# Kernel optimization log

Measured on AMD Instinct MI355X. Metric: run time of the kernel, lower is better.

## Reference

```python
"""Hybrid bidirectional encoder layer (Hymba-style parallel head groups).

One combined input projection feeds two token-mixer head groups that read the
same residual-stream input:
  A) grouped-query attention (8 query heads / 2 kv heads, head_dim 64) with
     per-head RMS-normalised q/k and 2-D axial rotary positions over a
     (ROWS x GRID_W) token grid, bidirectional, swept in 128-query blocks;
  B) bidirectional HGRN2 gated linear recurrence with state expansion
     (4 heads, 128x128 state per head), forget gate with learned per-layer
     lower bound, chunkwise form, forward + backward scans summed.
Each branch carries its own SiLU gate path (Mamba-style widening) from the
combined projection. Branch outputs are concatenated over head groups and
passed through one output projection. DeepNorm post-norm residual:
  x <- LayerNorm(alpha * x + sublayer(x)).

Inputs:  x (BATCH, SEQ, D_MODEL) float32 plus stacked per-layer weights.
Output:  (BATCH, SEQ, D_MODEL).
"""
import jax, jax.numpy as jnp
from jax import lax
import numpy as np

D_MODEL = 1024
BATCH = 8
SEQ = 4096
DEPTH = 1

GRID_W = 64
MIX_WIDTH = 1024
ATTN_WIDTH = 512
HEAD_DIM = 64
N_Q_HEADS = ATTN_WIDTH // HEAD_DIM
N_KV_HEADS = 2
KV_WIDTH = N_KV_HEADS * HEAD_DIM
AXIS_DIM = HEAD_DIM // 2
ROPE_THETA = 10000.0
Q_BLOCK = 128
HG_WIDTH = 512
HG_EXPAND = 128
HG_HEADS = HG_WIDTH // HG_EXPAND
HG_CHUNK = 64
RMS_EPS = 1e-6
LN_EPS = 1e-5
DEEPNORM_ALPHA = (2 * DEPTH) ** 0.25
DEEPNORM_BETA = (8 * DEPTH) ** -0.25
IN_SIZES = (ATTN_WIDTH, KV_WIDTH, KV_WIDTH, ATTN_WIDTH,
            HG_WIDTH, HG_WIDTH, HG_WIDTH, HG_WIDTH, HG_WIDTH)
IN_WIDTH = sum(IN_SIZES)


def rms_norm(x, w):
    xf = x.astype(jnp.float32)
    y = xf * lax.rsqrt(jnp.mean(xf * xf, axis=-1, keepdims=True) + RMS_EPS)
    return y * w.astype(jnp.float32)


def layer_norm(x, w, b):
    xf = x.astype(jnp.float32)
    mu = jnp.mean(xf, axis=-1, keepdims=True)
    xc = xf - mu
    var = jnp.mean(xc * xc, axis=-1, keepdims=True)
    return xc * lax.rsqrt(var + LN_EPS) * w.astype(jnp.float32) + b.astype(jnp.float32)


def axial_rope_tables(seq_len):
    rows = seq_len // GRID_W
    row = jnp.repeat(jnp.arange(rows, dtype=jnp.int32), GRID_W).astype(jnp.float32)
    col = jnp.tile(jnp.arange(GRID_W, dtype=jnp.int32), rows).astype(jnp.float32)
    inv = ROPE_THETA ** (-jnp.arange(0, AXIS_DIM, 2, dtype=jnp.float32) / AXIS_DIM)
    ang_r = row[:, None] * inv[None, :]
    ang_c = col[:, None] * inv[None, :]
    return jnp.cos(ang_r), jnp.sin(ang_r), jnp.cos(ang_c), jnp.sin(ang_c)


def _rotate(x, cos, sin):
    x1, x2 = jnp.split(x, 2, axis=-1)
    c = cos[:, None, :]
    s = sin[:, None, :]
    return jnp.concatenate([x1 * c - x2 * s, x2 * c + x1 * s], axis=-1)


def axial_rope(x, tabs):
    cos_r, sin_r, cos_c, sin_c = tabs
    x_row, x_col = jnp.split(x, 2, axis=-1)
    return jnp.concatenate([_rotate(x_row, cos_r, sin_r), _rotate(x_col, cos_c, sin_c)], axis=-1)


def block_attention(q, k, v):
    B, S = q.shape[0], q.shape[1]
    nb = S // Q_BLOCK
    G = N_Q_HEADS // N_KV_HEADS
    qb = q.reshape(B, nb, Q_BLOCK, N_KV_HEADS, G, HEAD_DIM).transpose(1, 0, 2, 3, 4, 5)
    scale = HEAD_DIM ** -0.5

    def one_block(qblk):
        s = jnp.einsum('bqhgd,bkhd->bhgqk', qblk, k).astype(jnp.float32) * scale
        p = jax.nn.softmax(s, axis=-1).astype(v.dtype)
        return jnp.einsum('bhgqk,bkhd->bqhgd', p, v)

    o = lax.map(one_block, qb)
    return o.transpose(1, 0, 2, 3, 4, 5).reshape(B, S, N_Q_HEADS * HEAD_DIM)


def hgrn2_chunk_scan(q, logf, i):
    B, T, H, K = q.shape
    V = i.shape[-1]
    N = T // HG_CHUNK
    q = q.reshape(B, N, HG_CHUNK, H, K)
    logf = logf.reshape(B, N, HG_CHUNK, H, K)
    i = i.reshape(B, N, HG_CHUNK, H, V)
    k = -jnp.expm1(logf)
    b = jnp.cumsum(logf, axis=2)
    b_last = b[:, :, -1:]
    b_mid = b[:, :, HG_CHUNK // 2:HG_CHUNK // 2 + 1]
    qm = q * jnp.exp(b - b_mid)
    km = k * jnp.exp(b_mid - b)
    A = jnp.einsum('bnthk,bnshk->bnhts', qm, km)
    tril = jnp.tril(jnp.ones((HG_CHUNK, HG_CHUNK), dtype=bool))
    A = jnp.where(tril, A, 0.0)
    o_intra = jnp.einsum('bnhts,bnshv->bnthv', A, i)
    U = jnp.einsum('bnshk,bnshv->bnhkv', k * jnp.exp(b_last - b), i)
    decay = jnp.exp(b_last[:, :, 0])

    def step(S, inp):
        d, u = inp
        return d[..., None] * S + u, S

    S0 = jnp.zeros((B, H, K, V), jnp.float32)
    _, S_prev = lax.scan(step, S0, (decay.swapaxes(0, 1), U.swapaxes(0, 1)))
    o_inter = jnp.einsum('bnthk,nbhkv->bnthv', q * jnp.exp(b), S_prev)
    return (o_intra + o_inter).reshape(B, T, H, V)


def hgrn2_bidirectional(q, i, z_fwd, z_bwd, lb):
    B, S = q.shape[0], q.shape[1]
    heads = lambda a: a.astype(jnp.float32).reshape(B, S, HG_HEADS, HG_EXPAND)
    qh = heads(jax.nn.silu(q.astype(jnp.float32))) * (HG_EXPAND ** -0.5)
    ih = heads(i)
    lbh = lb.reshape(2, HG_HEADS, HG_EXPAND)
    logf_f = jnp.log(lbh[0] + (1.0 - lbh[0]) * jax.nn.sigmoid(heads(z_fwd)))
    logf_b = jnp.log(lbh[1] + (1.0 - lbh[1]) * jax.nn.sigmoid(heads(z_bwd)))
    o_f = hgrn2_chunk_scan(qh, logf_f, ih)
    o_b = hgrn2_chunk_scan(qh[:, ::-1], logf_b[:, ::-1], ih[:, ::-1])[:, ::-1]
    return o_f + o_b


def setup_inputs(seed: int = 0) -> dict:
    key = jax.random.key(seed)
    ks = jax.random.split(key, 12)
    f32 = jnp.float32
    x = jax.random.normal(ks[0], (BATCH, SEQ, D_MODEL), f32)
    col_scale = jnp.concatenate([
        jnp.full((s,), DEEPNORM_BETA if idx in (2, 5) else 1.0, f32)
        for idx, s in enumerate(IN_SIZES)])
    w_in = jax.random.normal(ks[1], (DEPTH, D_MODEL, IN_WIDTH), f32) * (D_MODEL ** -0.5) * col_scale
    q_norm_w = 1.0 + 0.02 * jax.random.normal(ks[2], (DEPTH, HEAD_DIM), f32)
    k_norm_w = 1.0 + 0.02 * jax.random.normal(ks[3], (DEPTH, HEAD_DIM), f32)
    attn_norm_w = 1.0 + 0.02 * jax.random.normal(ks[4], (DEPTH, ATTN_WIDTH), f32)
    hg_lb_logits = 0.1 * jax.random.normal(ks[5], (2, DEPTH + 1, HG_WIDTH), f32)
    hg_norm_w = 1.0 + 0.02 * jax.random.normal(ks[6], (DEPTH, HG_EXPAND), f32)
    w_out = jax.random.normal(ks[7], (DEPTH, MIX_WIDTH, D_MODEL), f32) * (MIX_WIDTH ** -0.5) * DEEPNORM_BETA
    ln_w = 1.0 + 0.02 * jax.random.normal(ks[8], (DEPTH, D_MODEL), f32)
    ln_b = 0.02 * jax.random.normal(ks[9], (DEPTH, D_MODEL), f32)
    return {"x": x, "w_in": w_in, "q_norm_w": q_norm_w, "k_norm_w": k_norm_w,
            "attn_norm_w": attn_norm_w, "hg_lb_logits": hg_lb_logits, "hg_norm_w": hg_norm_w,
            "w_out": w_out, "ln_w": ln_w, "ln_b": ln_b}


def reference(x, w_in, q_norm_w, k_norm_w, attn_norm_w, hg_lb_logits, hg_norm_w, w_out, ln_w, ln_b):
    B, S = x.shape[0], x.shape[1]
    dt = x.dtype
    tabs = axial_rope_tables(S)
    lb_all = jnp.cumsum(jax.nn.softmax(hg_lb_logits.astype(jnp.float32), axis=1), axis=1)
    splits = [int(v) for v in np.cumsum(IN_SIZES)[:-1]]
    for l in range(DEPTH):
        proj = jnp.einsum('bsd,de->bse', x, w_in[l])
        aq, ak, av, ag, hq, hi, hff, hfb, hg = jnp.split(proj, splits, axis=-1)
        q = rms_norm(aq.reshape(B, S, N_Q_HEADS, HEAD_DIM), q_norm_w[l])
        k = rms_norm(ak.reshape(B, S, N_KV_HEADS, HEAD_DIM), k_norm_w[l])
        q = axial_rope(q, tabs).astype(dt)
        k = axial_rope(k, tabs).astype(dt)
        v = av.reshape(B, S, N_KV_HEADS, HEAD_DIM)
        attn = block_attention(q, k, v)
        attn_branch = rms_norm(attn, attn_norm_w[l]) * jax.nn.silu(ag.astype(jnp.float32))
        o = hgrn2_bidirectional(hq, hi, hff, hfb, lb_all[:, l, :])
        o = rms_norm(o, hg_norm_w[l]).reshape(B, S, HG_WIDTH)
        hg_branch = o * jax.nn.silu(hg.astype(jnp.float32))
        mix = jnp.concatenate([attn_branch, hg_branch], axis=-1).astype(dt)
        y = jnp.einsum('bse,ed->bsd', mix, w_out[l])
        x = layer_norm(DEEPNORM_ALPHA * x + y, ln_w[l], ln_b[l]).astype(dt)
    return x
```

## Files before the change

### kernel.hip

```cpp
#include <hip/hip_runtime.h>
#include <hip/hip_cooperative_groups.h>
#include <stdint.h>
#include <stdio.h>

namespace cg = cooperative_groups;

#ifndef ONE_LAUNCH
#define ONE_LAUNCH 1
#endif
#ifndef PROBE_P0
#define PROBE_P0 0
#endif
#ifndef PROBE_MIX
#define PROBE_MIX 0
#endif
#ifndef PROBE_P1
#define PROBE_P1 0
#endif
#ifndef PROBE_HG
#define PROBE_HG 0
#endif
#ifndef PROBE_AT
#define PROBE_AT 0
#endif
// ... 96 lines not shown
        t[kk * 65 + nn] = v.x; t[kk * 65 + nn + 1] = v.y; t[kk * 65 + nn + 2] = v.z; t[kk * 65 + nn + 3] = v.w;
      }
      __syncthreads();
      const int n = tid >> 2, kc = (tid & 3) * 16;
      uint32_t o[8];
#pragma unroll
      for (int j = 0; j < 8; ++j) o[j] = pack2(t[(kc + 2 * j) * 65 + n], t[(kc + 2 * j + 1) * 65 + n]);
      uint4* d = (uint4*)(dst + (size_t)(nt * 64 + n) * 1024 + kt * 64 + kc);
      d[0] = make_uint4(o[0], o[1], o[2], o[3]);
      d[1] = make_uint4(o[4], o[5], o[6], o[7]);
    }
  }
  for (int i = bid * 256 + tid; i < 2048; i += nblk * 256) {
    if (i < 1024) {
      const int pos = i >> 4, j = i & 15;
      const float inv = powf(10000.f, -(float)(2 * j) / 32.f);
      const float ang = (float)pos * inv;
      p.rope[i] = make_float2(cosf(ang), sinf(ang));
    } else {
      const int ii = i - 1024, dir = ii >> 9, wcol = ii & 511;
      const float l0 = p.lb_logits[(dir * 2 + 0) * 512 + wcol], l1 = p.lb_logits[(dir * 2 + 1) * 512 + wcol];
      const float mx = fmaxf(l0, l1);
      const float e0 = expf(l0 - mx), e1 = expf(l1 - mx);
      p.lbv[ii] = e0 / (e0 + e1);
    }
  }
}

constexpr int GP = 72;
constexpr int EP = 136;
constexpr int EPF = 132;
constexpr int GEMM_LDS = 2 * 2 * 128 * GP * 2;

DI void gemm_mainloop(const u16* __restrict__ A, const u16* __restrict__ B, int n0, int m0, char* smem, f32x16 (&acc)[2][2]) {
  const int tid = threadIdx.x, lane = tid & 63, w = __builtin_amdgcn_readfirstlane(tid >> 6);
  const int wn = w & 1, wm = w >> 1;
  const int lc = tid & 7, lr = tid >> 3;
  u16* sm = (u16*)smem;
  const u16* gA = A + (size_t)(n0 + lr) * 1024 + lc * 8;
  const u16* gB = B + (size_t)(m0 + lr) * 1024 + lc * 8;
#pragma unroll
  for (int a = 0; a < 2; ++a)
#pragma unroll
    for (int b = 0; b < 2; ++b)
#pragma unroll
      for (int i = 0; i < 16; ++i) acc[a][b][i] = 0.f;
  u32x4 ra0[4], rb0[4], ra1[4], rb1[4];
#pragma unroll
  for (int j = 0; j < 4; ++j) { ra0[j] = *(const u32x4*)(gA + (size_t)j * 32 * 1024); rb0[j] = *(const u32x4*)(gB + (size_t)j * 32 * 1024); }
#pragma unroll
  for (int j = 0; j < 4; ++j) { ra1[j] = *(const u32x4*)(gA + (size_t)j * 32 * 1024 + 64); rb1[j] = *(const u32x4*)(gB + (size_t)j * 32 * 1024 + 64); }
  __syncthreads();
#pragma unroll
  for (int j = 0; j < 4; ++j) {
    *(u32x4*)(sm + (0 * 128 + lr + 32 * j) * GP + lc * 8) = ra0[j];
    *(u32x4*)(sm + (1 * 128 + lr + 32 * j) * GP + lc * 8) = rb0[j];
  }
  __syncthreads();
  const int fr = lane & 31, fh = lane >> 5;
  const u16* fa = sm + (wn * 64 + fr) * GP + fh * 8;
  const u16* fb = sm + (128 + wm * 64 + fr) * GP + fh * 8;
#define GEMM_COMPUTE(ST)                                                                          \
  _Pragma("unroll") for (int ks = 0; ks < 4; ++ks) {                                              \
    bf16x8 af[2], bfr[2];                                                                         \
    _Pragma("unroll") for (int a = 0; a < 2; ++a) af[a] = *(const bf16x8*)(fa + ((ST) * 256 + a * 32) * GP + ks * 16);   \
    _Pragma("unroll") for (int b = 0; b < 2; ++b) bfr[b] = *(const bf16x8*)(fb + ((ST) * 256 + b * 32) * GP + ks * 16);  \
    _Pragma("unroll") for (int a = 0; a < 2; ++a)                                                 \
      _Pragma("unroll") for (int b = 0; b < 2; ++b) acc[a][b] = MFMA32(af[a], bfr[b], acc[a][b]); \
  }
  for (int kt = 0; kt < 16; kt += 2) {
    if (kt + 2 < 16) {
#pragma unroll
      for (int j = 0; j < 4; ++j) {
        ra0[j] = *(const u32x4*)(gA + (size_t)j * 32 * 1024 + (kt + 2) * 64);
        rb0[j] = *(const u32x4*)(gB + (size_t)j * 32 * 1024 + (kt + 2) * 64);
      }
    }
    __builtin_amdgcn_sched_barrier(0);
    GEMM_COMPUTE(0)
#pragma unroll
    for (int j = 0; j < 4; ++j) {
      *(u32x4*)(sm + ((2 + 0) * 128 + lr + 32 * j) * GP + lc * 8) = ra1[j];
      *(u32x4*)(sm + ((2 + 1) * 128 + lr + 32 * j) * GP + lc * 8) = rb1[j];
    }
    __syncthreads();
    if (kt + 3 < 16) {
#pragma unroll
      for (int j = 0; j < 4; ++j) {
        ra1[j] = *(const u32x4*)(gA + (size_t)j * 32 * 1024 + (kt + 3) * 64);
        rb1[j] = *(const u32x4*)(gB + (size_t)j * 32 * 1024 + (kt + 3) * 64);
      }
    }
    __builtin_amdgcn_sched_barrier(0);
    GEMM_COMPUTE(1)
    if (kt + 2 < 16) {
#pragma unroll
      for (int j = 0; j < 4; ++j) {
        *(u32x4*)(sm + (0 * 128 + lr + 32 * j) * GP + lc * 8) = ra0[j];
        *(u32x4*)(sm + (1 * 128 + lr + 32 * j) * GP + lc * 8) = rb0[j];
      }
    }
    __syncthreads();
  }
#undef GEMM_COMPUTE
}

struct XMap { int xcc, rank, nloc; };
__device__ void phase1(const Params& p, char* smem, int bid, int nblk, const XMap xm) {
  const int lane = threadIdx.x & 63, w = threadIdx.x >> 6;
  const int wn = w & 1, wm = w >> 1;
  const int r0 = lane & 31, h0 = lane >> 5;
  const int ntiles = xm.xcc >= 0 ? 960 : (MTOK / 128) * 30;
  for (int tile0 = xm.xcc >= 0 ? xm.rank : bid; tile0 < ntiles * (1 + PROBE_P1); tile0 += xm.xcc >= 0 ? xm.nloc : nblk) {
    const int tile = tile0 >= ntiles ? tile0 - ntiles : tile0;
    int mt, nt;
    if (xm.xcc >= 0) {
      int ml;
      if (tile < 768) { const int g = tile >> 8, rem = tile & 255, c = rem >> 6, q = rem & 63; ml = c * 8 + (q >> 3); nt = g * 8 + (q & 7); }
      else { const int t2 = tile - 768, c = t2 / 48, q = t2 % 48; ml = c * 8 + q / 6; nt = 24 + q % 6; }
      mt = xm.xcc * 32 + ml;
    } else { mt = tile / 30; nt = tile % 30; }
    f32x16 acc[2][2];
    gemm_mainloop(p.winT, p.xb, nt * 128, mt * 128, smem, acc);
    int r = r0, h = h0;
    asm volatile("" : "+v"(r), "+v"(h));
    u16* T = (u16*)smem;
    const int mbase = mt * 128 + wm * 64;
    if (nt <= 4) {
      const bool isq = nt < 4;
      const float* nw = isq ? p.q_norm_w : p.k_norm_w;
      const float sc = isq ? Q_PRESCALE : 1.0f;
#pragma unroll
      for (int b = 0; b < 2; ++b) {
        const int m = mbase + b * 32 + r;
        const int s = m & 4095;
        const int rp = s >> 6, cp = s & 63;
        float ss = 0.f;
#pragma unroll
        for (int a = 0; a < 2; ++a)
#pragma unroll
          for (int i = 0; i < 16; ++i) ss += acc[a][b][i] * acc[a][b][i];
        ss += __shfl_xor(ss, 32);
        const float rstd = rsqrtf(ss * (1.f / 64.f) + 1e-6f);
        u16* trow = T + (wm * 64 + b * 32 + r) * EP + wn * 64 + 4 * h;
#pragma unroll
        for (int a = 0; a < 2; ++a) {
          const int pos = a == 0 ? rp : cp;
          float y[16], o[16];
#pragma unroll
          for (int i = 0; i < 16; ++i) y[i] = acc[a][b][i] * rstd * nw[a * 32 + crow(i, h)];
#pragma unroll
          for (int i = 0; i < 8; ++i) {
            const float2 cs = p.rope[pos * 16 + crow(i, h)];
            o[i] = (y[i] * cs.x - y[i + 8] * cs.y) * sc;
            o[i + 8] = (y[i + 8] * cs.x + y[i] * cs.y) * sc;
          }
#pragma unroll
          for (int g = 0; g < 4; ++g) {
            u32x2 v; v.x = pack2(o[4 * g], o[4 * g + 1]); v.y = pack2(o[4 * g + 2], o[4 * g + 3]);
            *(u32x2*)(trow + a * 32 + 8 * g) = v;
          }
        }
      }
    } else if (nt == 5) {
#pragma unroll
      for (int b = 0; b < 2; ++b)
#pragma unroll
        for (int a = 0; a < 2; ++a)
#pragma unroll
          for (int i = 0; i < 16; ++i) T[(wn * 64 + a * 32 + crow(i, h)) * EP + wm * 64 + b * 32 + r] = f2bf(acc[a][b][i]);
    } else {
      const int gi = (nt - 6) >> 2;
      const int cb = ((nt - 6) & 3) * 128 + wn * 64;
#pragma unroll
      for (int b = 0; b < 2; ++b) {
        u16* trow = T + (wm * 64 + b * 32 + r) * EP + wn * 64 + 4 * h;
#pragma unroll
        for (int a = 0; a < 2; ++a)
#pragma unroll
          for (int g = 0; g < 4; ++g) {
            float v[4];
#pragma unroll
            for (int e = 0; e < 4; ++e) v[e] = acc[a][b][4 * g + e];
            u32x2 o;
            if (gi == 3 || gi == 4) {
              const float4 lb = *(const float4*)(p.lbv + (gi - 3) * 512 + cb + a * 32 + 8 * g + 4 * h);
              const float ox = __logf(lb.x + (1.f - lb.x) * __builtin_amdgcn_rcpf(1.f + __expf(-v[0])));
              const float oy = __logf(lb.y + (1.f - lb.y) * __builtin_amdgcn_rcpf(1.f + __expf(-v[1])));
              const float oz = __logf(lb.z + (1.f - lb.z) * __builtin_amdgcn_rcpf(1.f + __expf(-v[2])));
              const float ow = __logf(lb.w + (1.f - lb.w) * __builtin_amdgcn_rcpf(1.f + __expf(-v[3])));
              o.x = pack2h(ox, oy); o.y = pack2h(oz, ow);
            } else {
              if (gi == 0 || gi == 5) {
#pragma unroll
                for (int e = 0; e < 4; ++e) v[e] = silu_f(v[e]);
              } else if (gi == 1) {
#pragma unroll
                for (int e = 0; e < 4; ++e) v[e] = silu_f(v[e]) * HQ_SCALE;
              }
              o.x = pack2(v[0], v[1]); o.y = pack2(v[2], v[3]);
            }
            *(u32x2*)(trow + a * 32 + 8 * g) = o;
          }
      }
    }
    __syncthreads();
    {
      const int tid = threadIdx.x;
      const int ch = tid & 15, rw = tid >> 4;
      const int bi = (mt * 128) >> 12, s0 = (mt * 128) & 4095;
      u16* dbase; size_t rstride;
      if (nt < 4)       { dbase = p.q + ((size_t)(bi * 8 + nt * 2 + (ch >> 3)) * SEQ + s0) * 64 + (ch & 7) * 8; rstride = 64; }
      else if (nt == 4) { dbase = p.k + ((size_t)(bi * 2 + (ch >> 3)) * SEQ + s0) * 64 + (ch & 7) * 8; rstride = 64; }
      else if (nt == 5) { dbase = p.vT + (size_t)(bi * 2) * 64 * SEQ + s0 + ch * 8; rstride = SEQ; }
      else {
        const int gi = (nt - 6) >> 2;
        u16* gb = gi == 0 ? p.ga : gi == 1 ? p.hq : gi == 2 ? p.hi : gi == 3 ? p.lff : gi == 4 ? p.lfb : p.gh;
        dbase = gb + (size_t)(mt * 128) * 512 + ((nt - 6) & 3) * 128 + ch * 8; rstride = 512;
      }
#pragma unroll
      for (int j = 0; j < 8; ++j) {
        const int row = j * 16 + rw;
        const u32x4 v = *(const u32x4*)(T + row * EP + ch * 8);
        *(u32x4*)(dbase + (size_t)row * rstride) = v;
      }
    }
  }
}

constexpr int AP = 72;
constexpr int ATT_LDS = 2 * 2 * 64 * AP * 2;
DI float fast_exp2(float x) { return __builtin_amdgcn_exp2f(x); }

__device__ void attn_item(const Params& p, char* smem, int item) {
  const int tid = threadIdx.x, lane = tid & 63, w = __builtin_amdgcn_readfirstlane(tid >> 6), r = lane & 31, h = lane >> 5;
  const int qb = item & 31, head = (item >> 5) & 7, bi = item >> 8;
  const int kvh = head >> 2;
  const int q0 = qb * 128 + w * 32;
  u16* sm = (u16*)smem;
  bf16x8 qf[4];
  {
    const u16* qp = p.q + ((size_t)(bi * 8 + head) * SEQ + q0 + r) * 64 + h * 8;
#pragma unroll
    for (int ks = 0; ks < 4; ++ks) qf[ks] = *(const bf16x8*)(qp + ks * 16);
  }
  const int lc = tid & 7, lr = tid >> 3;
  const u16* kg = p.k + (size_t)(bi * 2 + kvh) * SEQ * 64 + (size_t)lr * 64 + lc * 8;
  const u16* vg = p.vT + (size_t)(bi * 2 + kvh) * 64 * SEQ + (size_t)lr * SEQ + lc * 8;
  const int kw = lr * AP + lc * 8;
  const int vw = lr * AP + (lc >> 1) * 16 + (lc & 1) * 4;
  u32x4 rk[2], rv[2];
#define ATT_LOADK(T) _Pragma("unroll") for (int j = 0; j < 2; ++j) rk[j] = *(const u32x4*)(kg + (size_t)((T) * 64 + j * 32) * 64);
#define ATT_LOADV(T) _Pragma("unroll") for (int j = 0; j < 2; ++j) rv[j] = *(const u32x4*)(vg + (size_t)j * 32 * SEQ + (T) * 64);
#define ATT_STOREK(S) _Pragma("unroll") for (int j = 0; j < 2; ++j) *(u32x4*)(sm + (S) * 64 * AP + kw + j * 32 * AP) = rk[j];
#define ATT_STOREV(S) _Pragma("unroll") for (int j = 0; j < 2; ++j) { u16* vd = sm + (2 + (S)) * 64 * AP + vw + j * 32 * AP; *(u32x2*)(vd) = rv[j].xy; *(u32x2*)(vd + 8) = rv[j].zw; }
#define ATT_QK(DST, S)                                                                      \
  _Pragma("unroll") for (int kt2 = 0; kt2 < 2; ++kt2) {                                     \
    _Pragma("unroll") for (int i = 0; i < 16; ++i) DST[kt2][i] = 0.f;                       \
    _Pragma("unroll") for (int ks = 0; ks < 4; ++ks) {                                      \
      const bf16x8 kf = *(const bf16x8*)(sm + (S) * 64 * AP + (kt2 * 32 + r) * AP + ks * 16 + h * 8); \
      DST[kt2] = MFMA32(kf, qf[ks], DST[kt2]);                                              \
    }                                                                                       \
  }
  ATT_LOADK(0) ATT_LOADV(0)
  __syncthreads();
  ATT_STOREK(0) ATT_STOREV(0)
  ATT_LOADK(1)
  ATT_STOREK(1)
  __syncthreads();
  f32x16 o[2];
#pragma unroll
  for (int dt = 0; dt < 2; ++dt)
#pragma unroll
    for (int i = 0; i < 16; ++i) o[dt][i] = 0.f;
  float mrun = -INFINITY, lsum = 0.f;
  f32x16 sa[2], sb[2];
  ATT_QK(sa, 0)
  __syncthreads();
#define ATT_STEP(CUR, NXT, T)                                                               \
  {                                                                                         \
    const int t_ = (T);                                                                     \
    if (t_ + 2 < 64) { ATT_LOADK(t_ + 2) }                                                  \
    if (t_ + 1 < 64) { ATT_LOADV(t_ + 1) }                                                  \
    if (t_ + 1 < 64) { ATT_QK(NXT, (t_ + 1) & 1) }                                          \
    float mx = CUR[0][0];                                                                   \
    _Pragma("unroll") for (int i = 1; i < 16; ++i) mx = fmaxf(mx, CUR[0][i]);               \
    _Pragma("unroll") for (int i = 0; i < 16; ++i) mx = fmaxf(mx, CUR[1][i]);               \
    mx = fmaxf(mx, __shfl_xor(mx, 32));                                                     \
    if (__any(mx > mrun)) {                                                                 \
      const float mn = fmaxf(mrun, mx);                                                     \
      const float al = fast_exp2(mrun - mn);                                                \
      lsum *= al;                                                                           \
      _Pragma("unroll") for (int dt = 0; dt < 2; ++dt)                                      \
        _Pragma("unroll") for (int i = 0; i < 16; ++i) o[dt][i] *= al;                      \
      mrun = mn;                                                                            \
    }                                                                                       \
    _Pragma("unroll") for (int kt2 = 0; kt2 < 2; ++kt2)                                     \
      _Pragma("unroll") for (int i = 0; i < 16; ++i) { const float e = fast_exp2(CUR[kt2][i] - mrun); CUR[kt2][i] = e; lsum += e; } \
    _Pragma("unroll") for (int s2 = 0; s2 < 4; ++s2) {                                      \
      u32x4 pk;                                                                             \
      pk.x = pack2(CUR[s2 >> 1][8 * (s2 & 1) + 0], CUR[s2 >> 1][8 * (s2 & 1) + 1]);         \
      pk.y = pack2(CUR[s2 >> 1][8 * (s2 & 1) + 2], CUR[s2 >> 1][8 * (s2 & 1) + 3]);         \
      pk.z = pack2(CUR[s2 >> 1][8 * (s2 & 1) + 4], CUR[s2 >> 1][8 * (s2 & 1) + 5]);         \
      pk.w = pack2(CUR[s2 >> 1][8 * (s2 & 1) + 6], CUR[s2 >> 1][8 * (s2 & 1) + 7]);         \
      const bf16x8 pf = __builtin_bit_cast(bf16x8, pk);                                     \
      _Pragma("unroll") for (int dt = 0; dt < 2; ++dt) {                                    \
        const bf16x8 vf = *(const bf16x8*)(sm + (2 + (t_ & 1)) * 64 * AP + (dt * 32 + r) * AP + s2 * 16 + h * 8); \
        o[dt] = MFMA32(vf, pf, o[dt]);                                                      \
      }                                                                                     \
    }                                                                                       \
    if (t_ + 2 < 64) { ATT_STOREK(t_ & 1) }                                                 \
    if (t_ + 1 < 64) { ATT_STOREV((t_ + 1) & 1) }                                           \
    __syncthreads();                                                                        \
  }
  for (int t = 0; t < 64; t += 2) {
    ATT_STEP(sa, sb, t)
    ATT_STEP(sb, sa, t + 1)
  }
#undef ATT_STEP
#undef ATT_QK
#undef ATT_LOADK
#undef ATT_LOADV
#undef ATT_STOREK
#undef ATT_STOREV
  lsum += __shfl_xor(lsum, 32);
  const float il = 1.f / lsum;
  u16* op = p.attn + ((size_t)bi * SEQ + q0 + r) * 512 + head * 64 + 4 * h;
#pragma unroll
  for (int dt = 0; dt < 2; ++dt)
#pragma unroll
    for (int g = 0; g < 4; ++g) {
      u32x2 v; v.x = pack2(o[dt][4 * g] * il, o[dt][4 * g + 1] * il); v.y = pack2(o[dt][4 * g + 2] * il, o[dt][4 * g + 3] * il);
      *(u32x2*)(op + dt * 32 + 8 * g) = v;
    }
}

constexpr int HQP = 136;
constexpr int HSP = 72;
constexpr int H_QM = 0;
constexpr int H_KM = H_QM + 64 * HQP * 2;
constexpr int H_KUT = H_KM + 64 * HQP * 2;
constexpr int H_IT = H_KUT + 128 * HSP * 2;
constexpr int H_F32 = H_IT + 128 * HSP * 2;
constexpr int HG_LDS = H_F32 + 7 * 128 * 4;

__device__ void hgrn_item(const Params& p, char* smem, int item) {
  const int tid = threadIdx.x, lane = tid & 63, w = __builtin_amdgcn_readfirstlane(tid >> 6), r = lane & 31, h = lane >> 5;
  const int dir = item & 1, hh = (item >> 1) & 3, bi = item >> 3;
  u16* QM = (u16*)(smem + H_QM);
  u16* KM = (u16*)(smem + H_KM);
// ... 34 lines not shown
  for (int c0 = 0; c0 < 64 * (1 + PROBE_HG); ++c0) {
    const int c = c0 & 63;
#if PROBE_HG
    if (c0 == 64) {
#pragma unroll
      for (int a = 0; a < 4; ++a)
#pragma unroll
        for (int i = 0; i < 16; ++i) S[a][i] = 0.f;
    }
#endif
    const int s0 = dir ? SEQ - 64 * (c + 1) : 64 * c;
    const size_t tb = (size_t)bi * SEQ + s0;
    const size_t tok0 = tb + (dir ? 63 - 2 * tp : 2 * tp), tok1 = tb + (dir ? 62 - 2 * tp : 2 * tp + 1);
    const u32x4 ia0 = *(const u32x4*)(p.hi + tok0 * 512 + colb + vc), ia1 = *(const u32x4*)(p.hi + tok0 * 512 + colb + vc + 8);
    const u32x4 ib0 = *(const u32x4*)(p.hi + tok1 * 512 + colb + vc), ib1 = *(const u32x4*)(p.hi + tok1 * 512 + colb + vc + 8);
    {
      float2 run = make_float2(0.f, 0.f);
#pragma unroll
      for (int e = 0; e < 16; ++e) { run.x += h2f_lo(lgv[e]); run.y += h2f_hi(lgv[e]); }
      *(float2*)(tot + w * 128 + 2 * kp) = run;
      if (w == 2) *(float2*)(first2 + 2 * kp) = make_float2(h2f_lo(lgv[0]), h2f_hi(lgv[0]));
    }
    __syncthreads();
    {
      const float2 t0 = *(const float2*)(tot + 2 * kp), t1 = *(const float2*)(tot + 128 + 2 * kp);
      const float2 t2 = *(const float2*)(tot + 256 + 2 * kp), t3 = *(const float2*)(tot + 384 + 2 * kp);
      const float2 f2 = *(const float2*)(first2 + 2 * kp);
      float2 pre = make_float2(0.f, 0.f);
      if (w > 0) { pre.x += t0.x; pre.y += t0.y; }
      if (w > 1) { pre.x += t1.x; pre.y += t1.y; }
      if (w > 2) { pre.x += t2.x; pre.y += t2.y; }
      const float2 bmid = make_float2(t0.x + t1.x + f2.x, t0.y + t1.y + f2.y);
      const float2 blast = make_float2(t0.x + t1.x + t2.x + t3.x, t0.y + t1.y + t2.y + t3.y);
      const float ccx = __expf(blast.x - bmid.x), ccy = __expf(blast.y - bmid.y);
      uint32_t kux[8], kuy[8];
      float pkx = 0.f, pky = 0.f;
      float2 run = make_float2(pre.x - bmid.x, pre.y - bmid.y);
#pragma unroll
      for (int e = 0; e < 16; ++e) {
        const float lgx = h2f_lo(lgv[e]), lgy = h2f_hi(lgv[e]);
        run.x += lgx; run.y += lgy;
        const float rx = run.x, ry = run.y;
        const float e1x = __expf(rx), e1y = __expf(ry), e2x = __expf(-rx), e2y = __expf(-ry);
        const float gx = 1.f - __expf(lgx), gy = 1.f - __expf(lgy);
        const float qx = __uint_as_float(qv[e] << 16), qy = __uint_as_float(qv[e] & 0xffff0000u);
        const float kmx = gx * e2x, kmy = gy * e2y;
        const int t = 16 * w + e;
        *(uint32_t*)(QM + t * HQP + pk0) = pack2(qx * e1x, qy * e1y);
        *(uint32_t*)(KM + t * HQP + pk0) = pack2(kmx, kmy);
        if (e & 1) { kux[e >> 1] = pack2(pkx, kmx * ccx); kuy[e >> 1] = pack2(pky, kmy * ccy); }
        else { pkx = kmx * ccx; pky = kmy * ccy; }
      }
      u32x4* d0 = (u32x4*)(KUT + (2 * kp) * HSP + 16 * w);
      u32x4* d1 = (u32x4*)(KUT + (2 * kp + 1) * HSP + 16 * w);
      u32x4 v;
      v.x = kux[0]; v.y = kux[1]; v.z = kux[2]; v.w = kux[3]; d0[0] = v;
      v.x = kux[4]; v.y = kux[5]; v.z = kux[6]; v.w = kux[7]; d0[1] = v;
      v.x = kuy[0]; v.y = kuy[1]; v.z = kuy[2]; v.w = kuy[3]; d1[0] = v;
      v.x = kuy[4]; v.y = kuy[5]; v.z = kuy[6]; v.w = kuy[7]; d1[1] = v;
      if (w == 0) {
        *(float2*)(emid + 2 * kp) = make_float2(__expf(bmid.x), __expf(bmid.y));
        *(float2*)(dec + 2 * kp) = make_float2(__expf(blast.x), __expf(blast.y));
      }
    }
    {
      uint32_t* d = (uint32_t*)(IT + vc * HSP + 2 * tp);
#pragma unroll
      for (int j = 0; j < 4; ++j) {
        d[(2 * j) * (HSP / 2)] = (ia0[j] & 0xffffu) | (ib0[j] << 16);
        d[(2 * j + 1) * (HSP / 2)] = (ia0[j] >> 16) | (ib0[j] & 0xffff0000u);
        d[(8 + 2 * j) * (HSP / 2)] = (ia1[j] & 0xffffu) | (ib1[j] << 16);
        d[(8 + 2 * j + 1) * (HSP / 2)] = (ia1[j] >> 16) | (ib1[j] & 0xffff0000u);
      }
    }
    __syncthreads();
    if (c0 + 1 < 64 * (1 + PROBE_HG)) HG_LOAD((c + 1) & 63)
    {
      const int ti = w >> 1, si = w & 1;
      f32x16 d;
#pragma unroll
      for (int i = 0; i < 16; ++i) d[i] = 0.f;
      if (w != 1) {
#pragma unroll
        for (int ks = 0; ks < 8; ++ks) {
          const bf16x8 af = *(const bf16x8*)(KM + (si * 32 + r) * HQP + ks * 16 + h * 8);
          const bf16x8 bf = *(const bf16x8*)(QM + (ti * 32 + r) * HQP + ks * 16 + h * 8);
          d = MFMA32(af, bf, d);
        }
      }
      __syncthreads();
      const int t = ti * 32 + r;
#pragma unroll
      for (int g = 0; g < 4; ++g) {
        const int sb = si * 32 + 8 * g + 4 * h;
        u32x2 v;
// ... 80 lines not shown
#pragma unroll
    for (int d = 0; d < 64; ++d) sc += qv[d] * bf2f(kp[(size_t)key * 64 + d]);
    const float mn = fmaxf(mx, sc);
    const float al = exp2f(mx - mn), pp = exp2f(sc - mn);
    l = l * al + pp;
#pragma unroll
    for (int d = 0; d < 64; ++d) acc[d] = acc[d] * al + pp * bf2f(vp[(size_t)d * SEQ + key]);
    mx = mn;
  }
  const float il = 1.f / l;
  u16* op = p.attn + ((size_t)bi * SEQ + s) * 512 + head * 64;
#pragma unroll
  for (int d = 0; d < 64; ++d) op[d] = f2bf(acc[d] * il);
}

__global__ __launch_bounds__(1024) void naive_hgrn(Params p) {
  __shared__ float red[8][128];
  const int dir = blockIdx.x & 1, hh = (blockIdx.x >> 1) & 3, bi = blockIdx.x >> 3;
  const int v = threadIdx.x & 127, kq = threadIdx.x >> 7;
  float S[16];
#pragma unroll
  for (int i = 0; i < 16; ++i) S[i] = 0.f;
  const u16* lf = dir ? p.lfb : p.lff;
  u16* o = dir ? p.ob : p.of;
  for (int step = 0; step < SEQ; ++step) {
    const int s = dir ? SEQ - 1 - step : step;
    const size_t base = ((size_t)bi * SEQ + s) * 512 + hh * 128;
    const float iv = bf2f(p.hi[base + v]);
    float part = 0.f;
#pragma unroll
    for (int kk = 0; kk < 16; ++kk) {
      const int k = kq * 16 + kk;
      const float lg = (float)__builtin_bit_cast(_Float16, lf[base + k]);
      const float f = expf(lg), g = -expm1f(lg);
      const float qk = bf2f(p.hq[base + k]);
      S[kk] = f * S[kk] + g * iv;
      part += S[kk] * qk;
    }
    red[kq][v] = part;
    __syncthreads();
    if (kq == 0) {
      float t = 0.f;
#pragma unroll
      for (int j = 0; j < 8; ++j) t += red[j][v];
      o[base + v] = f2bf(t);
    }
    __syncthreads();
  }
}

DI void unpack8(const uint4 u, float (&v)[8]) {
  v[0] = __uint_as_float(u.x << 16); v[1] = __uint_as_float(u.x & 0xffff0000u);
  v[2] = __uint_as_float(u.y << 16); v[3] = __uint_as_float(u.y & 0xffff0000u);
  v[4] = __uint_as_float(u.z << 16); v[5] = __uint_as_float(u.z & 0xffff0000u);
  v[6] = __uint_as_float(u.w << 16); v[7] = __uint_as_float(u.w & 0xffff0000u);
}
__device__ void phase_mix(const Params& p, int bid, int nblk) {
  const int lane = threadIdx.x & 63, w = threadIdx.x >> 6;
  u16* mix = p.mix;
  float wa[8], wh[8];
#pragma unroll
  for (int e = 0; e < 8; ++e) { wa[e] = p.attn_norm_w[lane * 8 + e]; wh[e] = p.hg_norm_w[(lane & 15) * 8 + e]; }
  const int stride = nblk * 4;
  for (int m0 = bid * 4 + w; m0 < MTOK; m0 += 4 * stride) {
    uint4 ua[4], ug[4], u1[4], u2[4], uh[4];
#pragma unroll
    for (int u = 0; u < 4; ++u) {
// ... 12 lines not shown
        unpack8(ua[u], a); unpack8(ug[u], g);
        float ss = 0.f;
#pragma unroll
        for (int e = 0; e < 8; ++e) ss += a[e] * a[e];
#pragma unroll
        for (int o = 32; o >= 1; o >>= 1) ss += __shfl_xor(ss, o);
        float rstd = rsqrtf(ss * (1.f / 512.f) + 1e-6f);
        float r[8];
#pragma unroll
        for (int e = 0; e < 8; ++e) r[e] = a[e] * rstd * wa[e] * g[e];
        uint4 o1; o1.x = pack2(r[0], r[1]); o1.y = pack2(r[2], r[3]); o1.z = pack2(r[4], r[5]); o1.w = pack2(r[6], r[7]);
        *(uint4*)(mix + (size_t)m * 1024 + lane * 8) = o1;
        unpack8(u1[u], f1); unpack8(u2[u], f2); unpack8(uh[u], g);
        ss = 0.f;
#pragma unroll
        for (int e = 0; e < 8; ++e) { a[e] = f1[e] + f2[e]; ss += a[e] * a[e]; }
#pragma unroll
        for (int o = 8; o >= 1; o >>= 1) ss += __shfl_xor(ss, o);
        rstd = rsqrtf(ss * (1.f / 128.f) + 1e-6f);
#pragma unroll
        for (int e = 0; e < 8; ++e) r[e] = a[e] * rstd * wh[e] * g[e];
        o1.x = pack2(r[0], r[1]); o1.y = pack2(r[2], r[3]); o1.z = pack2(r[4], r[5]); o1.w = pack2(r[6], r[7]);
        *(uint4*)(mix + (size_t)m * 1024 + 512 + lane * 8) = o1;
      }
    }
  }
}

__device__ void phase3(const Params& p, char* smem, int bid, int nblk, const XMap xm) {
  const int lane = threadIdx.x & 63, w = threadIdx.x >> 6;
  const int wn = w & 1, wm = w >> 1;
  const int r0 = lane & 31, h0 = lane >> 5;
  const int ntiles = xm.xcc >= 0 ? 256 : (MTOK / 128) * 8;
  for (int tile0 = xm.xcc >= 0 ? xm.rank : bid; tile0 < ntiles * (1 + PROBE_P3); tile0 += xm.xcc >= 0 ? xm.nloc : nblk) {
    const int tile = tile0 >= ntiles ? tile0 - ntiles : tile0;
    int mt, nt;
    if (xm.xcc >= 0) { const int c = tile >> 6, q = tile & 63; mt = xm.xcc * 32 + c * 8 + (q >> 3); nt = q & 7; }
    else { mt = tile >> 3; nt = tile & 7; }
    f32x16 acc[2][2];
    gemm_mainloop(p.woutT, p.mix, nt * 128, mt * 128, smem, acc);
    int r = r0, h = h0;
    asm volatile("" : "+v"(r), "+v"(h));
    float* T = (float*)smem;
#pragma unroll
    for (int b = 0; b < 2; ++b) {
      float* trow = T + (wm * 64 + b * 32 + r) * EPF + wn * 64 + 4 * h;
#pragma unroll
      for (int a = 0; a < 2; ++a)
#pragma unroll
        for (int g = 0; g < 4; ++g) {
          float4 o;
          o.x = acc[a][b][4 * g + 0]; o.y = acc[a][b][4 * g + 1]; o.z = acc[a][b][4 * g + 2]; o.w = acc[a][b][4 * g + 3];
          *(float4*)(trow + a * 32 + 8 * g) = o;
        }
    }
    __syncthreads();
    {
      const int tid = threadIdx.x;
      const int ch = tid & 31, rw = tid >> 5;
      const size_t gofs = (size_t)(mt * 128) * 1024 + nt * 128 + ch * 4;
#pragma unroll
      for (int j0 = 0; j0 < 16; j0 += 4) {
        float4 xv[4];
#pragma unroll
        for (int u = 0; u < 4; ++u) xv[u] = *(const float4*)(p.x + gofs + (size_t)((j0 + u) * 8 + rw) * 1024);
#pragma unroll
        for (int u = 0; u < 4; ++u) {
          const int row = (j0 + u) * 8 + rw;
          const float4 y = *(const float4*)(T + row * EPF + ch * 4);
          float4 o;
          o.x = DN_ALPHA * xv[u].x + y.x; o.y = DN_ALPHA * xv[u].y + y.y; o.z = DN_ALPHA * xv[u].z + y.z; o.w = DN_ALPHA * xv[u].w + y.w;
          *(float4*)(p.z + gofs + (size_t)row * 1024) = o;
        }
      }
    }
  }
}

__device__ void phase4(const Params& p, int bid, int nblk) {
  const int lane = threadIdx.x & 63, w = threadIdx.x >> 6;
  const int stride = nblk * 4;
  for (int m0 = bid * 4 + w; m0 < MTOK; m0 += 4 * stride) {
    float4 v[4][4];
#pragma unroll
    for (int u = 0; u < 4; ++u) {
      const int m = m0 + u * stride;
      if (m < MTOK) {
        const float4* row = (const float4*)(p.z + (size_t)m * 1024);
#pragma unroll
        for (int j = 0; j < 4; ++j) v[u][j] = row[lane + 64 * j];
      }
    }
#pragma unroll
    for (int u = 0; u < 4; ++u) {
      const int m = m0 + u * stride;
      if (m < MTOK) {
        float4* row = (float4*)(p.out + (size_t)m * 1024);
        float s = 0.f;
#pragma unroll
        for (int j = 0; j < 4; ++j) s += v[u][j].x + v[u][j].y + v[u][j].z + v[u][j].w;
#pragma unroll
        for (int o = 32; o >= 1; o >>= 1) s += __shfl_xor(s, o);
        const float mu = s * (1.f / 1024.f);
        float q = 0.f;
#pragma unroll
        for (int j = 0; j < 4; ++j) {
          v[u][j].x -= mu; v[u][j].y -= mu; v[u][j].z -= mu; v[u][j].w -= mu;
// ... 78 lines not shown
  }
  __syncthreads();
}

constexpr int MEGA_LDS = HG_LDS > GEMM_LDS ? HG_LDS : GEMM_LDS;
__global__ void __launch_bounds__(256, 2) mega_kernel(Params p) {
  __shared__ __attribute__((aligned(16))) char smem[MEGA_LDS];
  __shared__ uint4 xb_words;
  __shared__ int s_item;
  __shared__ int s_xm[4];
  cg::grid_group grid = cg::this_grid();
  const int bid = blockIdx.x, nblk = gridDim.x;
  if (threadIdx.x == 0) xb_words = make_uint4(0u, 0u, 0u, 0u);
  __syncthreads();
  unsigned my_rank;
  XcdBarrier xb = xcd_barrier_post(p.bar, (volatile LAS unsigned*)&xb_words, my_rank);
  if (p.out == nullptr) grid.sync();
  phase0(p, smem, bid, nblk);
#if PROBE_P0
  phase0(p, smem, bid, nblk);
#endif
  xcd_barrier(xb);
  if (threadIdx.x == 0) {
    unsigned sum = 0;
#pragma unroll
    for (int j = 0; j < 8; ++j) sum += xb_ld(&p.bar[XB_XCNT(j)]);
    const bool ok = sum == (unsigned)nblk && xb.x < 8u && xb_words.y == 8u;
    s_xm[0] = ok ? (int)xb.x : -1; s_xm[1] = (int)my_rank; s_xm[2] = (int)xb_words.x;
  }
  __syncthreads();
  XMap xm; xm.xcc = s_xm[0]; xm.rank = s_xm[1]; xm.nloc = s_xm[2];
  phase1(p, smem, bid, nblk, xm);
  xcd_barrier(xb);
  if (bid < 64) hgrn_item(p, smem, bid);
  for (;;) {
    __syncthreads();
    if (threadIdx.x == 0) s_item = atomicAdd(p.ctr, 1);
    __syncthreads();
    const int it = __builtin_amdgcn_readfirstlane(s_item);
    if (it >= 2048 * (1 + PROBE_AT)) break;
    attn_item(p, smem, it & 2047);
  }
  xcd_barrier(xb);
  phase_mix(p, bid, nblk);
#if PROBE_MIX
  phase_mix(p, bid, nblk);
#endif
  xcd_barrier(xb);
  phase3(p, smem, bid, nblk, xm);
  xcd_barrier(xb);
  phase4(p, bid, nblk);
}

__global__ __launch_bounds__(256) void k_phase0(Params p) { __shared__ __attribute__((aligned(16))) char smem[64 * 65 * 4]; phase0(p, smem, blockIdx.x, gridDim.x); }
__global__ __launch_bounds__(256) void k_phase1(Params p) { __shared__ __attribute__((aligned(16))) char smem[GEMM_LDS]; XMap xm; xm.xcc = -1; xm.rank = 0; xm.nloc = 1; phase1(p, smem, blockIdx.x, gridDim.x, xm); }
__global__ __launch_bounds__(256) void k_attn(Params p) { __shared__ __attribute__((aligned(16))) char smem[ATT_LDS]; for (int it = blockIdx.x; it < 2048; it += gridDim.x) attn_item(p, smem, it); }
__global__ __launch_bounds__(256) void k_hgrn(Params p) { __shared__ __attribute__((aligned(16))) char smem[HG_LDS]; for (int it = blockIdx.x; it < 64; it += gridDim.x) hgrn_item(p, smem, it); }
__global__ __launch_bounds__(256) void k_mix(Params p) { phase_mix(p, blockIdx.x, gridDim.x); }
__global__ __launch_bounds__(256) void k_phase3(Params p) { __shared__ __attribute__((aligned(16))) char smem[GEMM_LDS]; XMap xm; xm.xcc = -1; xm.rank = 0; xm.nloc = 1; phase3(p, smem, blockIdx.x, gridDim.x, xm); }
__global__ __launch_bounds__(256) void k_phase4(Params p) { phase4(p, blockIdx.x, gridDim.x); }

extern "C" void kernel_launch(void* const* d_in, const int* in_sizes, int n_in, void* d_out, int out_size, void* d_ws, size_t ws_size,
                              hipStream_t stream) {
  Params p{};
  p.x = (const float*)d_in[0]; p.w_in = (const float*)d_in[1]; p.q_norm_w = (const float*)d_in[2]; p.k_norm_w = (const float*)d_in[3];
  p.attn_norm_w = (const float*)d_in[4]; p.lb_logits = (const float*)d_in[5]; p.hg_norm_w = (const float*)d_in[6];
  p.w_out = (const float*)d_in[7]; p.ln_w = (const float*)d_in[8]; p.ln_b = (const float*)d_in[9];
// ... 52 lines not shown
```

Baseline: 1.126 ms.

## Prefetch next GEMM tile across epilogue, deepen attention prefetch, switch gates to log2

The GEMM loop is split into an issue step and a run step, so the next tile's first global loads are issued before the current tile's epilogue in both the input and output projections. Attention gets double-buffered K/V registers with prefetch one step deeper. Its online softmax now seeds the QK accumulator with the negative running max, so the subtraction before exp2 disappears. Forget-gate log values are produced in base-2 via the hardware log, so the HGRN exponentials become exp2. The HGRN dispatch also loops in case there are fewer than 64 blocks. The cost is higher register pressure from the extra live prefetch registers, plus some numerical risk from the reworked max shifting.

After: 1.117 ms. About the same (-0.8%).

```diff
diff --git a/kernel.hip b/kernel.hip
--- a/kernel.hip
+++ b/kernel.hip
@@ -152,7 +152,19 @@
 constexpr int EPF = 132;
 constexpr int GEMM_LDS = 2 * 2 * 128 * GP * 2;
 
-DI void gemm_mainloop(const u16* __restrict__ A, const u16* __restrict__ B, int n0, int m0, char* smem, f32x16 (&acc)[2][2]) {
+DI void gemm_issue(const u16* __restrict__ A, const u16* __restrict__ B, int n0, int m0,
+                   u32x4 (&ra0)[4], u32x4 (&rb0)[4], u32x4 (&ra1)[4], u32x4 (&rb1)[4]) {
+  const int tid = threadIdx.x;
+  const int lc = tid & 7, lr = tid >> 3;
+  const u16* gA = A + (size_t)(n0 + lr) * 1024 + lc * 8;
+  const u16* gB = B + (size_t)(m0 + lr) * 1024 + lc * 8;
+#pragma unroll
+  for (int j = 0; j < 4; ++j) { ra0[j] = *(const u32x4*)(gA + (size_t)j * 32 * 1024); rb0[j] = *(const u32x4*)(gB + (size_t)j * 32 * 1024); }
+#pragma unroll
+  for (int j = 0; j < 4; ++j) { ra1[j] = *(const u32x4*)(gA + (size_t)j * 32 * 1024 + 64); rb1[j] = *(const u32x4*)(gB + (size_t)j * 32 * 1024 + 64); }
+}
+DI void gemm_run(const u16* __restrict__ A, const u16* __restrict__ B, int n0, int m0, char* smem, f32x16 (&acc)[2][2],
+                 u32x4 (&ra0)[4], u32x4 (&rb0)[4], u32x4 (&ra1)[4], u32x4 (&rb1)[4]) {
   const int tid = threadIdx.x, lane = tid & 63, w = __builtin_amdgcn_readfirstlane(tid >> 6);
   const int wn = w & 1, wm = w >> 1;
   const int lc = tid & 7, lr = tid >> 3;
@@ -165,11 +177,6 @@
     for (int b = 0; b < 2; ++b)
 #pragma unroll
       for (int i = 0; i < 16; ++i) acc[a][b][i] = 0.f;
-  u32x4 ra0[4], rb0[4], ra1[4], rb1[4];
-#pragma unroll
-  for (int j = 0; j < 4; ++j) { ra0[j] = *(const u32x4*)(gA + (size_t)j * 32 * 1024); rb0[j] = *(const u32x4*)(gB + (size_t)j * 32 * 1024); }
-#pragma unroll
-  for (int j = 0; j < 4; ++j) { ra1[j] = *(const u32x4*)(gA + (size_t)j * 32 * 1024 + 64); rb1[j] = *(const u32x4*)(gB + (size_t)j * 32 * 1024 + 64); }
   __syncthreads();
 #pragma unroll
   for (int j = 0; j < 4; ++j) {
@@ -231,17 +238,29 @@
   const int wn = w & 1, wm = w >> 1;
   const int r0 = lane & 31, h0 = lane >> 5;
   const int ntiles = xm.xcc >= 0 ? 960 : (MTOK / 128) * 30;
-  for (int tile0 = xm.xcc >= 0 ? xm.rank : bid; tile0 < ntiles * (1 + PROBE_P1); tile0 += xm.xcc >= 0 ? xm.nloc : nblk) {
+  const int tstep = xm.xcc >= 0 ? xm.nloc : nblk;
+  const int tend = ntiles * (1 + PROBE_P1);
+  auto coords = [&](int tile0, int& mt, int& nt) {
     const int tile = tile0 >= ntiles ? tile0 - ntiles : tile0;
-    int mt, nt;
     if (xm.xcc >= 0) {
       int ml;
       if (tile < 768) { const int g = tile >> 8, rem = tile & 255, c = rem >> 6, q = rem & 63; ml = c * 8 + (q >> 3); nt = g * 8 + (q & 7); }
       else { const int t2 = tile - 768, c = t2 / 48, q = t2 % 48; ml = c * 8 + q / 6; nt = 24 + q % 6; }
       mt = xm.xcc * 32 + ml;
     } else { mt = tile / 30; nt = tile % 30; }
+  };
+  u32x4 ra0[4], rb0[4], ra1[4], rb1[4];
+  int tile0 = xm.xcc >= 0 ? xm.rank : bid;
+  int mt = 0, nt = 0;
+  if (tile0 < tend) { coords(tile0, mt, nt); gemm_issue(p.winT, p.xb, nt * 128, mt * 128, ra0, rb0, ra1, rb1); }
+  while (tile0 < tend) {
     f32x16 acc[2][2];
-    gemm_mainloop(p.winT, p.xb, nt * 128, mt * 128, smem, acc);
+    gemm_run(p.winT, p.xb, nt * 128, mt * 128, smem, acc, ra0, rb0, ra1, rb1);
+    const int mt_c = mt, nt_c = nt;
+    tile0 += tstep;
+    if (tile0 < tend) { coords(tile0, mt, nt); gemm_issue(p.winT, p.xb, nt * 128, mt * 128, ra0, rb0, ra1, rb1); }
+    {
+    const int mt = mt_c, nt = nt_c;
     int r = r0, h = h0;
     asm volatile("" : "+v"(r), "+v"(h));
     u16* T = (u16*)smem;
@@ -305,10 +324,10 @@
             u32x2 o;
             if (gi == 3 || gi == 4) {
               const float4 lb = *(const float4*)(p.lbv + (gi - 3) * 512 + cb + a * 32 + 8 * g + 4 * h);
-              const float ox = __logf(lb.x + (1.f - lb.x) * __builtin_amdgcn_rcpf(1.f + __expf(-v[0])));
-              const float oy = __logf(lb.y + (1.f - lb.y) * __builtin_amdgcn_rcpf(1.f + __expf(-v[1])));
-              const float oz = __logf(lb.z + (1.f - lb.z) * __builtin_amdgcn_rcpf(1.f + __expf(-v[2])));
-              const float ow = __logf(lb.w + (1.f - lb.w) * __builtin_amdgcn_rcpf(1.f + __expf(-v[3])));
+              const float ox = __builtin_amdgcn_logf(lb.x + (1.f - lb.x) * __builtin_amdgcn_rcpf(1.f + __expf(-v[0])));
+              const float oy = __builtin_amdgcn_logf(lb.y + (1.f - lb.y) * __builtin_amdgcn_rcpf(1.f + __expf(-v[1])));
+              const float oz = __builtin_amdgcn_logf(lb.z + (1.f - lb.z) * __builtin_amdgcn_rcpf(1.f + __expf(-v[2])));
+              const float ow = __builtin_amdgcn_logf(lb.w + (1.f - lb.w) * __builtin_amdgcn_rcpf(1.f + __expf(-v[3])));
               o.x = pack2h(ox, oy); o.y = pack2h(oz, ow);
             } else {
               if (gi == 0 || gi == 5) {
@@ -345,6 +364,7 @@
         *(u32x4*)(dbase + (size_t)row * rstride) = v;
       }
     }
+    }
   }
 }
 
@@ -369,54 +389,59 @@
   const u16* vg = p.vT + (size_t)(bi * 2 + kvh) * 64 * SEQ + (size_t)lr * SEQ + lc * 8;
   const int kw = lr * AP + lc * 8;
   const int vw = lr * AP + (lc >> 1) * 16 + (lc & 1) * 4;
-  u32x4 rk[2], rv[2];
-#define ATT_LOADK(T) _Pragma("unroll") for (int j = 0; j < 2; ++j) rk[j] = *(const u32x4*)(kg + (size_t)((T) * 64 + j * 32) * 64);
-#define ATT_LOADV(T) _Pragma("unroll") for (int j = 0; j < 2; ++j) rv[j] = *(const u32x4*)(vg + (size_t)j * 32 * SEQ + (T) * 64);
-#define ATT_STOREK(S) _Pragma("unroll") for (int j = 0; j < 2; ++j) *(u32x4*)(sm + (S) * 64 * AP + kw + j * 32 * AP) = rk[j];
-#define ATT_STOREV(S) _Pragma("unroll") for (int j = 0; j < 2; ++j) { u16* vd = sm + (2 + (S)) * 64 * AP + vw + j * 32 * AP; *(u32x2*)(vd) = rv[j].xy; *(u32x2*)(vd + 8) = rv[j].zw; }
+  u32x4 rkA[2], rvA[2], rkB[2], rvB[2];
+#define ATT_LOADK(RK, T) _Pragma("unroll") for (int j = 0; j < 2; ++j) RK[j] = *(const u32x4*)(kg + (size_t)((T) * 64 + j * 32) * 64);
+#define ATT_LOADV(RV, T) _Pragma("unroll") for (int j = 0; j < 2; ++j) RV[j] = *(const u32x4*)(vg + (size_t)j * 32 * SEQ + (T) * 64);
+#define ATT_STOREK(RK, S) _Pragma("unroll") for (int j = 0; j < 2; ++j) *(u32x4*)(sm + (S) * 64 * AP + kw + j * 32 * AP) = RK[j];
+#define ATT_STOREV(RV, S) _Pragma("unroll") for (int j = 0; j < 2; ++j) { u16* vd = sm + (2 + (S)) * 64 * AP + vw + j * 32 * AP; *(u32x2*)(vd) = RV[j].xy; *(u32x2*)(vd + 8) = RV[j].zw; }
 #define ATT_QK(DST, S)                                                                      \
   _Pragma("unroll") for (int kt2 = 0; kt2 < 2; ++kt2) {                                     \
-    _Pragma("unroll") for (int i = 0; i < 16; ++i) DST[kt2][i] = 0.f;                       \
+    _Pragma("unroll") for (int i = 0; i < 16; ++i) DST[kt2][i] = MINIT;                     \
     _Pragma("unroll") for (int ks = 0; ks < 4; ++ks) {                                      \
       const bf16x8 kf = *(const bf16x8*)(sm + (S) * 64 * AP + (kt2 * 32 + r) * AP + ks * 16 + h * 8); \
       DST[kt2] = MFMA32(kf, qf[ks], DST[kt2]);                                              \
     }                                                                                       \
   }
-  ATT_LOADK(0) ATT_LOADV(0)
+  ATT_LOADK(rkA, 0) ATT_LOADV(rvA, 0)
+  ATT_LOADK(rkB, 1)
   __syncthreads();
-  ATT_STOREK(0) ATT_STOREV(0)
-  ATT_LOADK(1)
-  ATT_STOREK(1)
+  ATT_STOREK(rkA, 0) ATT_STOREV(rvA, 0)
+  ATT_STOREK(rkB, 1)
+  ATT_LOADK(rkA, 2) ATT_LOADV(rvA, 1)
   __syncthreads();
   f32x16 o[2];
 #pragma unroll
   for (int dt = 0; dt < 2; ++dt)
 #pragma unroll
     for (int i = 0; i < 16; ++i) o[dt][i] = 0.f;
-  float mrun = -INFINITY, lsum = 0.f;
+  float mrun = 0.f, lsum = 0.f;
   f32x16 sa[2], sb[2];
-  ATT_QK(sa, 0)
+  { const float MINIT = 0.f; ATT_QK(sa, 0) }
   __syncthreads();
-#define ATT_STEP(CUR, NXT, T)                                                               \
+#define ATT_STEP(CUR, NXT, T, RKW, RVW, RKL, RVL)                                           \
   {                                                                                         \
     const int t_ = (T);                                                                     \
-    if (t_ + 2 < 64) { ATT_LOADK(t_ + 2) }                                                  \
-    if (t_ + 1 < 64) { ATT_LOADV(t_ + 1) }                                                  \
-    if (t_ + 1 < 64) { ATT_QK(NXT, (t_ + 1) & 1) }                                          \
+    if (t_ + 3 < 64) { ATT_LOADK(RKL, t_ + 3) }     \
+    if (t_ + 2 < 64) { ATT_LOADV(RVL, t_ + 2) }                                             \
+    const float mref_ = mrun;                    \
     float mx = CUR[0][0];                                                                   \
     _Pragma("unroll") for (int i = 1; i < 16; ++i) mx = fmaxf(mx, CUR[0][i]);               \
     _Pragma("unroll") for (int i = 0; i < 16; ++i) mx = fmaxf(mx, CUR[1][i]);               \
     mx = fmaxf(mx, __shfl_xor(mx, 32));                                                     \
-    if (__any(mx > mrun)) {                                                                 \
-      const float mn = fmaxf(mrun, mx);                                                     \
-      const float al = fast_exp2(mrun - mn);                                                \
+    float shift = 0.f;                                                                      \
+    if (t_ == 0 || __any(mx > 0.f)) {     \
+      shift = t_ == 0 ? mx : fmaxf(mx, 0.f);                                                \
+      const float al = fast_exp2(-shift);                                                   \
       lsum *= al;                                                                           \
       _Pragma("unroll") for (int dt = 0; dt < 2; ++dt)                                      \
         _Pragma("unroll") for (int i = 0; i < 16; ++i) o[dt][i] *= al;                      \
-      mrun = mn;                                                                            \
+      mrun = mref_ + shift;                                                                 \
+      _Pragma("unroll") for (int kt2 = 0; kt2 < 2; ++kt2)                                   \
+        _Pragma("unroll") for (int i = 0; i < 16; ++i) CUR[kt2][i] -= shift;                \
     }                                                                                       \
+    if (t_ + 1 < 64) { const float MINIT = -mrun; ATT_QK(NXT, (t_ + 1) & 1) }               \
     _Pragma("unroll") for (int kt2 = 0; kt2 < 2; ++kt2)                                     \
-      _Pragma("unroll") for (int i = 0; i < 16; ++i) { const float e = fast_exp2(CUR[kt2][i] - mrun); CUR[kt2][i] = e; lsum += e; } \
+      _Pragma("unroll") for (int i = 0; i < 16; ++i) { const float e = fast_exp2(CUR[kt2][i]); CUR[kt2][i] = e; lsum += e; } \
     _Pragma("unroll") for (int s2 = 0; s2 < 4; ++s2) {                                      \
       u32x4 pk;                                                                             \
       pk.x = pack2(CUR[s2 >> 1][8 * (s2 & 1) + 0], CUR[s2 >> 1][8 * (s2 & 1) + 1]);         \
@@ -429,13 +454,13 @@
         o[dt] = MFMA32(vf, pf, o[dt]);                                                      \
       }                                                                                     \
     }                                                                                       \
-    if (t_ + 2 < 64) { ATT_STOREK(t_ & 1) }                                                 \
-    if (t_ + 1 < 64) { ATT_STOREV((t_ + 1) & 1) }                                           \
+    if (t_ + 2 < 64) { ATT_STOREK(RKW, t_ & 1) }                                            \
+    if (t_ + 1 < 64) { ATT_STOREV(RVW, (t_ + 1) & 1) }                                      \
     __syncthreads();                                                                        \
   }
   for (int t = 0; t < 64; t += 2) {
-    ATT_STEP(sa, sb, t)
-    ATT_STEP(sb, sa, t + 1)
+    ATT_STEP(sa, sb, t, rkA, rvA, rkB, rvB)
+    ATT_STEP(sb, sa, t + 1, rkB, rvB, rkA, rvA)
   }
 #undef ATT_STEP
 #undef ATT_QK
@@ -536,7 +561,7 @@
       if (w > 2) { pre.x += t2.x; pre.y += t2.y; }
       const float2 bmid = make_float2(t0.x + t1.x + f2.x, t0.y + t1.y + f2.y);
       const float2 blast = make_float2(t0.x + t1.x + t2.x + t3.x, t0.y + t1.y + t2.y + t3.y);
-      const float ccx = __expf(blast.x - bmid.x), ccy = __expf(blast.y - bmid.y);
+      const float ccx = fast_exp2(blast.x - bmid.x), ccy = fast_exp2(blast.y - bmid.y);
       uint32_t kux[8], kuy[8];
       float pkx = 0.f, pky = 0.f;
       float2 run = make_float2(pre.x - bmid.x, pre.y - bmid.y);
@@ -545,8 +570,8 @@
         const float lgx = h2f_lo(lgv[e]), lgy = h2f_hi(lgv[e]);
         run.x += lgx; run.y += lgy;
         const float rx = run.x, ry = run.y;
-        const float e1x = __expf(rx), e1y = __expf(ry), e2x = __expf(-rx), e2y = __expf(-ry);
-        const float gx = 1.f - __expf(lgx), gy = 1.f - __expf(lgy);
+        const float e1x = fast_exp2(rx), e1y = fast_exp2(ry), e2x = fast_exp2(-rx), e2y = fast_exp2(-ry);
+        const float gx = 1.f - fast_exp2(lgx), gy = 1.f - fast_exp2(lgy);
         const float qx = __uint_as_float(qv[e] << 16), qy = __uint_as_float(qv[e] & 0xffff0000u);
         const float kmx = gx * e2x, kmy = gy * e2y;
         const int t = 16 * w + e;
@@ -563,8 +588,8 @@
       v.x = kuy[0]; v.y = kuy[1]; v.z = kuy[2]; v.w = kuy[3]; d1[0] = v;
       v.x = kuy[4]; v.y = kuy[5]; v.z = kuy[6]; v.w = kuy[7]; d1[1] = v;
       if (w == 0) {
-        *(float2*)(emid + 2 * kp) = make_float2(__expf(bmid.x), __expf(bmid.y));
-        *(float2*)(dec + 2 * kp) = make_float2(__expf(blast.x), __expf(blast.y));
+        *(float2*)(emid + 2 * kp) = make_float2(fast_exp2(bmid.x), fast_exp2(bmid.y));
+        *(float2*)(dec + 2 * kp) = make_float2(fast_exp2(blast.x), fast_exp2(blast.y));
       }
     }
     {
@@ -711,7 +736,7 @@
     for (int kk = 0; kk < 16; ++kk) {
       const int k = kq * 16 + kk;
       const float lg = (float)__builtin_bit_cast(_Float16, lf[base + k]);
-      const float f = expf(lg), g = -expm1f(lg);
+      const float f = exp2f(lg), g = 1.f - f;
       const float qk = bf2f(p.hq[base + k]);
       S[kk] = f * S[kk] + g * iv;
       part += S[kk] * qk;
@@ -790,13 +815,25 @@
   const int wn = w & 1, wm = w >> 1;
   const int r0 = lane & 31, h0 = lane >> 5;
   const int ntiles = xm.xcc >= 0 ? 256 : (MTOK / 128) * 8;
-  for (int tile0 = xm.xcc >= 0 ? xm.rank : bid; tile0 < ntiles * (1 + PROBE_P3); tile0 += xm.xcc >= 0 ? xm.nloc : nblk) {
+  const int tstep = xm.xcc >= 0 ? xm.nloc : nblk;
+  const int tend = ntiles * (1 + PROBE_P3);
+  auto coords = [&](int tile0, int& mt, int& nt) {
     const int tile = tile0 >= ntiles ? tile0 - ntiles : tile0;
-    int mt, nt;
     if (xm.xcc >= 0) { const int c = tile >> 6, q = tile & 63; mt = xm.xcc * 32 + c * 8 + (q >> 3); nt = q & 7; }
     else { mt = tile >> 3; nt = tile & 7; }
+  };
+  u32x4 ra0[4], rb0[4], ra1[4], rb1[4];
+  int tile0 = xm.xcc >= 0 ? xm.rank : bid;
+  int mt = 0, nt = 0;
+  if (tile0 < tend) { coords(tile0, mt, nt); gemm_issue(p.woutT, p.mix, nt * 128, mt * 128, ra0, rb0, ra1, rb1); }
+  while (tile0 < tend) {
     f32x16 acc[2][2];
-    gemm_mainloop(p.woutT, p.mix, nt * 128, mt * 128, smem, acc);
+    gemm_run(p.woutT, p.mix, nt * 128, mt * 128, smem, acc, ra0, rb0, ra1, rb1);
+    const int mt_c = mt, nt_c = nt;
+    tile0 += tstep;
+    if (tile0 < tend) { coords(tile0, mt, nt); gemm_issue(p.woutT, p.mix, nt * 128, mt * 128, ra0, rb0, ra1, rb1); }
+    {
+    const int mt = mt_c, nt = nt_c;
     int r = r0, h = h0;
     asm volatile("" : "+v"(r), "+v"(h));
     float* T = (float*)smem;
@@ -831,6 +868,7 @@
           *(float4*)(p.z + gofs + (size_t)row * 1024) = o;
         }
       }
+    }
     }
   }
 }
@@ -975,7 +1013,7 @@
   XMap xm; xm.xcc = s_xm[0]; xm.rank = s_xm[1]; xm.nloc = s_xm[2];
   phase1(p, smem, bid, nblk, xm);
   xcd_barrier(xb);
-  if (bid < 64) hgrn_item(p, smem, bid);
+  for (int it = bid; it < 64; it += nblk) hgrn_item(p, smem, it);
   for (;;) {
     __syncthreads();
     if (threadIdx.x == 0) s_item = atomicAdd(p.ctr, 1);
```
